# Kernel tuning notes

Measured on AMD Instinct MI355X. Metric: run time of the kernel, lower is better.

The kernel has to match this reference:

```python
import math
import jax, jax.numpy as jnp
from jax import lax
import numpy as np

D_MODEL = 1024
BATCH = 4
SEQ = 4096
DEPTH = 1
DEC_BATCH = 32
DEC_SEQ = 4
PAST_LEN = 8192
PAGE_SIZE = 128

HEAD_DIM = 64
NSA_HEADS = 8
NSA_KV_HEADS = 2
NSA_GROUP = NSA_HEADS // NSA_KV_HEADS
CMP_LEN = 32
CMP_STRIDE = 16
CMP_RATIO = CMP_LEN // CMP_STRIDE
CMP_HIDDEN = 64
SLC_BLOCK = 64
SLC_RATIO = SLC_BLOCK // CMP_STRIDE
N_SELECT = 16
WINDOW = 512
Q_BLOCK = 128
N_KV_SLOTS = 6
GLA_HEADS = 4
GLA_DK = 64
GLA_DV = 128
GLA_LOWRANK = 16
GLA_NORMALIZER = 16.0
GLA_CHUNK = 32
N_BUCKETS = 32
MAX_DISTANCE = 128
D_FF = ((8 * D_MODEL + 767) // 768) * 256
D_PLE = 256
EPS = 1e-6
NEG_INF = -1e30
FORCED_SCORE = 1e9

NSA_Q_DIM = NSA_HEADS * HEAD_DIM
NSA_KV_DIM = N_KV_SLOTS * NSA_KV_HEADS * HEAD_DIM
NSA_GATE_DIM = 3 * NSA_HEADS
GLA_QK_DIM = GLA_HEADS * GLA_DK
GLA_V_DIM = GLA_HEADS * GLA_DV
MIX_WIDTH = NSA_Q_DIM + GLA_V_DIM
IN_SPLITS = (NSA_Q_DIM, NSA_KV_DIM, NSA_GATE_DIM, GLA_QK_DIM, GLA_QK_DIM, GLA_V_DIM, GLA_LOWRANK, GLA_V_DIM)
IN_DIM = sum(IN_SPLITS)


def rmsnorm(x, g):
    xf = x.astype(jnp.float32)
    xf = xf * lax.rsqrt(jnp.mean(xf * xf, axis=-1, keepdims=True) + EPS)
    return xf.astype(x.dtype) * g


def t5_bucket(dist):
    n = jnp.maximum(dist, 0)
    max_exact = N_BUCKETS // 2
    nf = jnp.maximum(n, 1).astype(jnp.float32)
    large = max_exact + (jnp.log(nf / max_exact) / math.log(MAX_DISTANCE / max_exact)
                         * (N_BUCKETS - max_exact)).astype(jnp.int32)
    large = jnp.minimum(large, N_BUCKETS - 1)
    return jnp.where(n < max_exact, n, large)


def split_projection(xn, w_in):
    B, T, _ = xn.shape
    offs = np.cumsum(IN_SPLITS)[:-1].tolist()
    q_n, kv, gt, q_g, k_g, v_g, lr, g_g = jnp.split(xn @ w_in, offs, axis=-1)
    q_n = q_n.reshape(B, T, NSA_KV_HEADS, NSA_GROUP, HEAD_DIM)
    kv = kv.reshape(B, T, N_KV_SLOTS, NSA_KV_HEADS, HEAD_DIM)
    gt = jax.nn.sigmoid(gt).reshape(B, T, 3, NSA_KV_HEADS, NSA_GROUP, 1)
    q_g = q_g.reshape(B, T, GLA_HEADS, GLA_DK) * (GLA_DK ** -0.5)
    k_g = k_g.reshape(B, T, GLA_HEADS, GLA_DK)
    v_g = v_g.reshape(B, T, GLA_HEADS, GLA_DV)
    g_g = g_g.reshape(B, T, GLA_HEADS, GLA_DV)
    return q_n, kv, gt, q_g, k_g, v_g, lr, g_g


def compress_rows(rows, pe, w1, w2):
    B, T, G, HD = rows.shape
    nb = T // CMP_STRIDE
    sub = rows[:, :nb * CMP_STRIDE].reshape(B, nb, CMP_STRIDE, G, HD)
    pe_r = pe.reshape(CMP_RATIO, CMP_STRIDE, HD)
    w1_r = w1.reshape(CMP_RATIO, CMP_STRIDE, HD, CMP_HIDDEN)
    n_cmp = nb - CMP_RATIO + 1
    h = sum(jnp.einsum('bnsgd,sdh->bngh', sub[:, j:j + n_cmp] + pe_r[j][:, None, :], w1_r[j])
            for j in range(CMP_RATIO))
    return jnp.einsum('bngh,hd->bngd', jax.nn.gelu(h), w2)


def nsa_query_block(q, pos, k_cmp, v_cmp, k_slc, v_slc, rel_bias):
    B, Q, G, R, _ = q.shape
    scale = HEAD_DIM ** -0.5
    n_cmp = k_cmp.shape[1]
    n_slc = k_slc.shape[2]
    blk_end = jnp.arange(n_cmp, dtype=jnp.int32) * CMP_STRIDE + (CMP_LEN - 1)
    dist_c = pos[:, None] - blk_end[None, :]
    vis_c = (dist_c >= 0)[None, :, :, None, None]
    bias_c = rel_bias[t5_bucket(dist_c)].reshape(Q, n_cmp, G, R)
    s_c = jnp.einsum('bqgrd,bngd->bqngr', q, k_cmp).astype(jnp.float32) * scale + bias_c
    p_c = jax.nn.softmax(jnp.where(vis_c, s_c, NEG_INF), axis=2) * vis_c
    o_cmp = jnp.einsum('bqngr,bngd->bqgrd', p_c.astype(v_cmp.dtype), v_cmp)
    imp = jnp.swapaxes(p_c.sum(-1), 2, 3)
    lead = CMP_RATIO - 1
    total = SLC_RATIO * n_slc + lead
    imp = jnp.pad(imp, ((0, 0), (0, 0), (0, 0), (lead, total - lead - n_cmp)))
    span = SLC_RATIO * (n_slc - 1) + 1
    imp_slc = sum(imp[..., m - n + lead: m - n + lead + span: SLC_RATIO]
                  for m in range(SLC_RATIO) for n in range(CMP_RATIO))
    blk = jnp.arange(n_slc, dtype=jnp.int32)[None, :]
    cur = (pos // SLC_BLOCK)[:, None]
    vis_s = blk * SLC_BLOCK <= pos[:, None]
    forced = (blk == 0) | (blk == cur) | (blk == cur - 1)
    score = jnp.where(forced[None, :, None], FORCED_SCORE,
                      jnp.where(vis_s[None, :, None], imp_slc, -1.0))
    n_sel = min(N_SELECT, n_slc)
    _, idx = lax.top_k(score, n_sel)
    b_idx = jnp.arange(B)[:, None, None, None]
    g_idx = jnp.arange(G)[None, None, :, None]
    n_keys = n_sel * SLC_BLOCK
    ks = k_slc[b_idx, g_idx, idx].reshape(B, Q, G, n_keys, HEAD_DIM)
    vs = v_slc[b_idx, g_idx, idx].reshape(B, Q, G, n_keys, HEAD_DIM)
    key_pos = (idx[..., None] * SLC_BLOCK + jnp.arange(SLC_BLOCK, dtype=jnp.int32)).reshape(B, Q, G, n_keys)
    dist_s = pos[None, :, None, None] - key_pos
    table_g = rel_bias.reshape(N_BUCKETS, G, R).transpose(1, 0, 2)
    bias_s = table_g[g_idx, t5_bucket(dist_s)]
    s_s = jnp.einsum('bqgrd,bqgkd->bqgkr', q, ks).astype(jnp.float32) * scale + bias_s
    p_s = jax.nn.softmax(jnp.where((dist_s >= 0)[..., None], s_s, NEG_INF), axis=3)
    o_slc = jnp.einsum('bqgkr,bqgkd->bqgrd', p_s.astype(vs.dtype), vs)
    return o_cmp, o_slc


def nsa_global(q, pos, rows, cmp_pe, cmp_w1, cmp_w2, rel_bias, q_block):
    B, T = rows.shape[:2]
    k_cmp = compress_rows(rows[:, :, 0], cmp_pe[0], cmp_w1[0], cmp_w2[0])
    v_cmp = compress_rows(rows[:, :, 1], cmp_pe[1], cmp_w1[1], cmp_w2[1])
    n_slc = -(-T // SLC_BLOCK)
    slc = jnp.pad(rows[:, :, 2:4], ((0, 0), (0, n_slc * SLC_BLOCK - T), (0, 0), (0, 0), (0, 0)))
    slc = slc.reshape(B, n_slc, SLC_BLOCK, 2, NSA_KV_HEADS, HEAD_DIM).transpose(3, 0, 4, 1, 2, 5)
    Q = q.shape[1]
    nqb = Q // q_block
    qb = jnp.swapaxes(q.reshape(B, nqb, q_block, NSA_KV_HEADS, NSA_GROUP, HEAD_DIM), 0, 1)
    pb = pos.reshape(nqb, q_block)
    o_cmp, o_slc = lax.map(
        lambda a: nsa_query_block(a[0], a[1], k_cmp, v_cmp, slc[0], slc[1], rel_bias), (qb, pb))
    o_cmp = jnp.swapaxes(o_cmp, 0, 1).reshape(B, Q, NSA_KV_HEADS, NSA_GROUP, HEAD_DIM)
    o_slc = jnp.swapaxes(o_slc, 0, 1).reshape(B, Q, NSA_KV_HEADS, NSA_GROUP, HEAD_DIM)
    return o_cmp, o_slc


def window_attend(q, k, v, q_pos, k_pos, rel_bias):
    B, N, Q, G, R, _ = q.shape
    K = k.shape[2]
    dist = q_pos[:, :, None] - k_pos[:, None, :]
    valid = ((dist >= 0) & (dist < WINDOW) & (k_pos[:, None, :] >= 0))[None, :, :, :, None, None]
    bias = rel_bias[t5_bucket(dist)].reshape(N, Q, K, G, R)
    s = jnp.einsum('bnqgrd,bnkgd->bnqkgr', q, k).astype(jnp.float32) * (HEAD_DIM ** -0.5) + bias
    p = jax.nn.softmax(jnp.where(valid, s, NEG_INF), axis=3)
    return jnp.einsum('bnqkgr,bnkgd->bnqgrd', p.astype(v.dtype), v)


def gla_chunked(q, k, v, log_a, s0):
    B, T, H, _ = q.shape
    DV = v.shape[-1]
    C = min(GLA_CHUNK, T)
    nc = -(-T // C)
    pad = nc * C - T

    def blocks(a):
        a = jnp.pad(a.astype(jnp.float32), ((0, 0), (0, pad), (0, 0), (0, 0)))
        return jnp.swapaxes(a.reshape(B, nc, C, H, a.shape[-1]), 0, 1)

    causal = jnp.tril(jnp.ones((C, C), dtype=bool))

    def step(S, blk):
        qc, kc, vc, ac = blk
        b = jnp.cumsum(ac, axis=1)
        qe = qc * jnp.exp(b)
        ke = kc * jnp.exp(-b)
        att = jnp.where(causal, jnp.einsum('bihd,bjhd->bhij', qe, ke), 0.0)
        o = jnp.einsum('bhij,bjhv->bihv', att, vc) + jnp.einsum('bihd,bhdv->bihv', qe, S)
        b_last = b[:, -1]
        kd = kc * jnp.exp(b_last[:, None] - b)
        S = S * jnp.exp(b_last)[..., None] + jnp.einsum('bjhd,bjhv->bhdv', kd, vc)
        return S, o

    S, o = lax.scan(step, s0.astype(jnp.float32), (blocks(q), blocks(k), blocks(v), blocks(log_a)))
    o = jnp.swapaxes(o, 0, 1).reshape(B, nc * C, H, DV)[:, :T]
    return o, S


def gla_branch(q_g, k_g, v_g, lr, w_gk, b_gk, s0):
    B, T = q_g.shape[:2]
    log_a = jax.nn.log_sigmoid((lr @ w_gk + b_gk).astype(jnp.float32)) / GLA_NORMALIZER
    o, S = gla_chunked(q_g, k_g, v_g, log_a.reshape(B, T, GLA_HEADS, GLA_DK), s0)
    return o.astype(q_g.dtype), S


def mixer_output(o_cmp, o_slc, o_win, gates, o_gla, g_gla, gla_norm, w_o):
    B, T = o_cmp.shape[:2]
    o_nsa = (gates[:, :, 0] * o_cmp + gates[:, :, 1] * o_slc + gates[:, :, 2] * o_win).reshape(B, T, NSA_Q_DIM)
    o_g = (rmsnorm(o_gla, gla_norm) * jax.nn.silu(g_gla)).reshape(B, T, GLA_V_DIM)
    return jnp.concatenate([o_nsa, o_g], axis=-1) @ w_o


def mix_prompt(xn, w_in, cmp_pe, cmp_w1, cmp_w2, w_gk, b_gk, gla_norm, w_o, rel_bias):
    B, T, _ = xn.shape
    q_n, kv, gates, q_g, k_g, v_g, lr, g_g = split_projection(xn, w_in)
    pos = jnp.arange(T, dtype=jnp.int32)
    o_cmp, o_slc = nsa_global(q_n, pos, kv[:, :, :4], cmp_pe, cmp_w1, cmp_w2, rel_bias, min(Q_BLOCK, T))
    nb = T // Q_BLOCK
    nwb = WINDOW // Q_BLOCK
    wk = jnp.pad(kv[:, :, 4:], ((0, 0), (nwb * Q_BLOCK, 0), (0, 0), (0, 0), (0, 0)))
    wk = wk.reshape(B, nb + nwb, Q_BLOCK, 2, NSA_KV_HEADS, HEAD_DIM)
    band = jnp.concatenate([wk[:, j:j + nb] for j in range(nwb + 1)], axis=2)
    k_pos = (jnp.arange(nb, dtype=jnp.int32)[:, None] - nwb) * Q_BLOCK + jnp.arange((nwb + 1) * Q_BLOCK, dtype=jnp.int32)[None, :]
    o_win = window_attend(q_n.reshape(B, nb, Q_BLOCK, NSA_KV_HEADS, NSA_GROUP, HEAD_DIM),
                          band[:, :, :, 0], band[:, :, :, 1], pos.reshape(nb, Q_BLOCK), k_pos, rel_bias)
    o_win = o_win.reshape(B, T, NSA_KV_HEADS, NSA_GROUP, HEAD_DIM)
    s0 = jnp.zeros((B, GLA_HEADS, GLA_DK, GLA_DV), jnp.float32)
    o_gla, s_new = gla_branch(q_g, k_g, v_g, lr, w_gk, b_gk, s0)
    out = mixer_output(o_cmp, o_slc, o_win, gates, o_gla, g_g, gla_norm, w_o)
# ... rest of the reference not shown
```

## Files before the change

kernel.hip:

```cpp
#include <hip/hip_runtime.h>
#include <cstdio>
#include <cstdint>

constexpr int DM = 1024, TP = 16384, TS = 128, MTOT = TP + TS, MPAD = 16640, SEQ = 4096, NBATCH = 4, DBATCH = 32, DSEQ = 4, PAST = 8192;
constexpr int NPROJ = 3072, DFF = 2816, DPLE = 256, NGU = 2 * DFF;
constexpr int C_QN = 0, C_KV = 512, C_WIN = 1024, C_GT = 1280, C_QG = 1304, C_KG = 1560, C_VG = 1816, C_LR = 2328, C_GG = 2344, NIN = 2856;
constexpr float EPS = 1e-6f;
constexpr size_t O_Y = 0, O_KV = (size_t)MTOT * 1024, O_WINP = O_KV + (size_t)MTOT * 512, O_WINS = O_WINP + 4 * 512 * 256,
                 O_GLAP = O_WINS + (size_t)32 * 512 * 256, O_GLAS = O_GLAP + 4 * 4 * 64 * 128, O_END = O_GLAS + (size_t)32 * 4 * 64 * 128;
namespace pg8 {
#define PG8_LAS __attribute__((address_space(3)))
typedef unsigned short bf16_t;
typedef short bf16x8 __attribute__((ext_vector_type(8)));
typedef float f32x4 __attribute__((ext_vector_type(4)));
typedef unsigned u32x4 __attribute__((ext_vector_type(4)));
constexpr int BM = 256, BK = 64, HALF = 128, HTB = HALF * BK * 2  , STAGE_BYTES = 8 * HTB, NXCD = 8, WGM = 8;

__host__ __device__ __forceinline__ int lds_byte(int r, int c) { const int st = (r >> 4) * 2 + (c >> 5), rr = r & 15, cc = c & 31, ob = rr * 64 + cc * 2; return st * 1024 + (ob ^ (((ob >> 9) & 1) << 5)); }
__host__ __device__ __forceinline__ void stage_rc(int b, int& R, int& C) { const int st = b / 1024, sb = b % 1024, swz = sb ^ (((sb >> 9) & 1) << 5); R = (st >> 1) * 16 + swz / 64; C = (st & 1) * 32 + (swz % 64) / 2; }
__host__ __device__ __forceinline__ int perm32(int rho) { const int n = rho >> 4, i = rho & 15; return 8 * (i >> 2) + 4 * n + (i & 3); }

struct Unit { int pm, pn; };
struct Gemm { const bf16_t* A; const bf16_t* Bt; int M, N, K; };

// ... 471 lines not shown
            for (int j = 0; j < 4; ++j) v[q][j] = xr[64 * j]; } else {
#pragma unroll
            for (int j = 0; j < 4; ++j) v[q][j] = (f32x4){0.f, 0.f, 0.f, 0.f}; } }
#pragma unroll
        for (int q = 0; q < 2; ++q) { const int m = m0 + q * NGW; if (m < MPAD) {
            float s = 0.f;
#pragma unroll
            for (int j = 0; j < 4; ++j) s += (v[q][j].x * v[q][j].x + v[q][j].y * v[q][j].y) + (v[q][j].z * v[q][j].z + v[q][j].w * v[q][j].w);
            const float rstd = 1.0f / sqrtf(wave_sum(s) * (1.f / DM) + EPS);
            GAS unsigned long long* o8 = (GAS unsigned long long*)(XN + (size_t)m * DM) + lane; const GAS f32x4* gr = (const GAS f32x4*)A.in[8] + lane;
#pragma unroll
            for (int j = 0; j < 4; ++j) { const f32x4 gg = gr[64 * j];
                o8[64 * j] = (unsigned long long)pk2(v[q][j].x * rstd * gg.x, v[q][j].y * rstd * gg.y) | ((unsigned long long)pk2(v[q][j].z * rstd * gg.z, v[q][j].w * rstd * gg.w) << 32); } } }
    }
    bf16* PP = (bf16*)(ws + WS_PPLE);
    for (int m0 = gw; m0 < MPAD; m0 += 4 * NGW) {
        f32x4 v[4];
#pragma unroll
        for (int q = 0; q < 4; ++q) { const int m = m0 + q * NGW; v[q] = (f32x4){0.f, 0.f, 0.f, 0.f}; if (m < MTOT) v[q] = ((const GAS f32x4*)((m < TP) ? A.in[6] + (size_t)m * DPLE : A.in[7] + (size_t)(m - TP) * DPLE))[lane]; }
#pragma unroll
        for (int q = 0; q < 4; ++q) { const int m = m0 + q * NGW; if (m < MPAD) { v2u o; o.x = pk2(v[q].x, v[q].y); o.y = pk2(v[q].z, v[q].w); ((GAS v2u*)(PP + (size_t)m * DPLE))[lane] = o;
            if (m >= MTOT) { GAS v4u* z = (GAS v4u*)((bf16*)(ws + WS_MIX) + (size_t)m * DM) + lane; z[0] = (v4u){0, 0, 0, 0}; z[64] = (v4u){0, 0, 0, 0}; } } }
    }
    for (int it0 = gw; it0 < DBATCH * 508; it0 += 4 * NGW) {
        f32x4 v[4];
#pragma unroll
        for (int q = 0; q < 4; ++q) { const int it = it0 + q * NGW; if (it < DBATCH * 508) { const int b = it / 508, r = it % 508; v[q] = ((const GAS f32x4*)(A.in[3] + (size_t)(b * 512 + r + 4) * 256))[lane]; } }
#pragma unroll
        for (int q = 0; q < 4; ++q) { const int it = it0 + q * NGW; if (it < DBATCH * 508) { const int b = it / 508, r = it % 508; ((GAS f32x4*)(A.out + O_WINS + (size_t)(b * 512 + r) * 256))[lane] = v[q]; } }
    }
}

constexpr float LOG2E = 1.4426950408889634f;
typedef short v4i16_t __attribute__((ext_vector_type(4)));
__device__ __forceinline__ s16x4 vtr(LAS const unsigned char* p) { return __builtin_bit_cast(s16x4, __builtin_amdgcn_ds_read_tr16_b64_v4i16((LAS v4i16_t*)p)); }
__device__ __forceinline__ unsigned cvtpk(float lo, float hi) { typedef float f2 __attribute__((ext_vector_type(2))); typedef __bf16 b2 __attribute__((ext_vector_type(2))); f2 v = {lo, hi}; b2 b = __builtin_convertvector(v, b2); return __builtin_bit_cast(unsigned, b); }
__device__ __forceinline__ int t5_bucket(int n) {
    if (n < 16) return n;
    const int large = 16 + (int)(logf((float)n / 16.0f) / 2.0794415416798357f * 16.0f);
    return large < 31 ? large : 31;
}
constexpr int HI_BASE = 131072 + 512, AT_LUT = HI_BASE, HI_IMPA = AT_LUT + 4096, HI_IMPB = HI_IMPA + 2176, HI_SEL = HI_IMPB + 2176, HI_SCS = HI_SEL + 128, HI_TL = HI_SCS + 512, HI_XCH = HI_TL + 512, HI_Q = HI_XCH + 8192, HI_END = HI_Q + 64;
constexpr int AT_K0 = 0, AT_V0 = 16384, AT_ST = 32768  , AT_IMPA = 65536, AT_IMPB = AT_IMPA + 64 * 65 * 4 + 64, AT_SEL = AT_IMPB + 64 * 65 * 4 + 64, AT_MISC = AT_SEL + 1024, AT_QF = ((AT_MISC + 4096 + 1023) / 1024) * 1024, AT_END = AT_QF + 32768;
struct AttnLane {
    int koff;
    int kx;
    int voff0, voff1;
    int r32, h;
};
__device__ __forceinline__ AttnLane attn_lane(int lane) {
    AttnLane L; L.r32 = lane & 31; L.h = lane >> 5; L.koff = L.r32 * 128; L.kx = (L.r32 >> 1) & 7;
    const int i16 = lane & 15, q = i16 >> 2, p = i16 & 3, g1 = (lane >> 4) & 1;
    const int base = (4 * L.h + q) * 128 + g1 * 32 + (p >> 1) * 16 + (p & 1) * 8;
    L.voff0 = base + ((q >> 1) * 64); L.voff1 = base + (((q >> 1) ^ 1) * 64);
    return L;
}
__device__ __forceinline__ void attn_fill_lut(LAS float* lut, const float* rel_bias, int tid) {
    for (int e = tid; e < 1024; e += NWAVES * 64) { const int dist = e >> 3, hd = e & 7; lut[e] = rel_bias[t5_bucket(dist) * 8 + hd] * LOG2E; }
}
__device__ __forceinline__ void attn_commit(LAS unsigned char* kb, LAS unsigned char* vb, int tid, v4u k, v4u v) {
    const int row = tid >> 3, ch = tid & 7;
    *(LAS v4u*)(kb + row * 128 + ((ch ^ ((row >> 1) & 7)) << 4)) = k;
    *(LAS v4u*)(vb + row * 128 + ((ch ^ (((row >> 1) & 1) << 2)) << 4)) = v;
}
__device__ __forceinline__ f32x16 attn_qk(LAS const unsigned char* kb, int hf, const AttnLane& L, const bf16x8 (&qf)[4]) {
    f32x16 s = {};
#pragma unroll
    for (int ks = 0; ks < 4; ++ks) { const bf16x8 kf = *(LAS const bf16x8*)(kb + hf * 4096 + L.koff + (((2 * ks + L.h) ^ L.kx) << 4)); s = __builtin_amdgcn_mfma_f32_32x32x16_bf16(kf, qf[ks], s, 0, 0, 0); }
    return s;
}
__device__ __forceinline__ void attn_pv(LAS const unsigned char* vb, int hf, const AttnLane& L, const f32x16& p, f32x16 (&o)[2]) {
#pragma unroll
    for (int s = 0; s < 2; ++s) {
        v4u pw; pw.x = cvtpk(p[8 * s + 0], p[8 * s + 1]); pw.y = cvtpk(p[8 * s + 2], p[8 * s + 3]); pw.z = cvtpk(p[8 * s + 4], p[8 * s + 5]); pw.w = cvtpk(p[8 * s + 6], p[8 * s + 7]);
        const bf16x8 pb = __builtin_bit_cast(bf16x8, pw);
        const int rb = (32 * hf + 16 * s) * 128;
        { const s16x4 lo = vtr(vb + rb + L.voff0), hi = vtr(vb + rb + 1024 + L.voff0); const bf16x8 vf = {lo[0], lo[1], lo[2], lo[3], hi[0], hi[1], hi[2], hi[3]};
          o[0] = __builtin_amdgcn_mfma_f32_32x32x16_bf16(vf, pb, o[0], 0, 0, 0); }
        { const s16x4 lo = vtr(vb + rb + L.voff1), hi = vtr(vb + rb + 1024 + L.voff1); const bf16x8 vf = {lo[0], lo[1], lo[2], lo[3], hi[0], hi[1], hi[2], hi[3]};
          o[1] = __builtin_amdgcn_mfma_f32_32x32x16_bf16(vf, pb, o[1], 0, 0, 0); }
    }
}
__device__ __forceinline__ float max16(const f32x16& a) {
    float m0 = fmaxf(fmaxf(a[0], a[1]), fmaxf(a[2], a[3])), m1 = fmaxf(fmaxf(a[4], a[5]), fmaxf(a[6], a[7])), m2 = fmaxf(fmaxf(a[8], a[9]), fmaxf(a[10], a[11])), m3 = fmaxf(fmaxf(a[12], a[13]), fmaxf(a[14], a[15]));
    return fmaxf(fmaxf(m0, m1), fmaxf(m2, m3));
}
__device__ __forceinline__ float sum16(const f32x16& a) {
    return ((a[0] + a[1]) + (a[2] + a[3])) + ((a[4] + a[5]) + (a[6] + a[7])) + (((a[8] + a[9]) + (a[10] + a[11])) + ((a[12] + a[13]) + (a[14] + a[15])));
}
__device__ __forceinline__ float xmax32(float v) { const auto rr = __builtin_amdgcn_permlane32_swap(__float_as_uint(v), __float_as_uint(v), false, false); return fmaxf(__uint_as_float(rr[0]), __uint_as_float(rr[1])); }
__device__ __forceinline__ float xsum32(float v) { const auto rr = __builtin_amdgcn_permlane32_swap(__float_as_uint(v), __float_as_uint(v), false, false); return __uint_as_float(rr[0]) + __uint_as_float(rr[1]); }
__device__ __forceinline__ void attn_softmax_pv(LAS const unsigned char* vb, const AttnLane& L, f32x16& t0, f32x16& t1, float& m, float& lh, f32x16 (&o)[2]) {
    const float tm = xmax32(fmaxf(max16(t0), max16(t1)));
    if (__any(tm > m + 8.0f)) {
        const float mn = fmaxf(m, tm), mu0 = (mn == -INFINITY) ? 0.f : mn;
        const float alpha = __builtin_amdgcn_exp2f(m - mu0);
#pragma unroll
        for (int r = 0; r < 16; ++r) { o[0][r] *= alpha; o[1][r] *= alpha; }
        lh *= alpha; m = mn;
    }
    const float mu = (m == -INFINITY) ? 0.f : m;
#pragma unroll
    for (int r = 0; r < 16; ++r) { t0[r] = __builtin_amdgcn_exp2f(t0[r] - mu); t1[r] = __builtin_amdgcn_exp2f(t1[r] - mu); }
    lh += sum16(t0) + sum16(t1);
    attn_pv(vb, 0, L, t0, o); attn_pv(vb, 1, L, t1, o);
}
__device__ __forceinline__ void attn_softmax_pv2(LAS const unsigned char* vbA, LAS const unsigned char* vbB, const AttnLane& L, f32x16& a0, f32x16& a1, f32x16& b0, f32x16& b1, float& m, float& lh, f32x16 (&o)[2]) {
    const float tm = xmax32(fmaxf(fmaxf(max16(a0), max16(a1)), fmaxf(max16(b0), max16(b1))));
    if (__any(tm > m + 8.0f)) {
        const float mn = fmaxf(m, tm), mu0 = (mn == -INFINITY) ? 0.f : mn;
        const float alpha = __builtin_amdgcn_exp2f(m - mu0);
#pragma unroll
        for (int r = 0; r < 16; ++r) { o[0][r] *= alpha; o[1][r] *= alpha; }
        lh *= alpha; m = mn;
    }
    const float mu = (m == -INFINITY) ? 0.f : m;
#pragma unroll
    for (int r = 0; r < 16; ++r) { a0[r] = __builtin_amdgcn_exp2f(a0[r] - mu); a1[r] = __builtin_amdgcn_exp2f(a1[r] - mu); }
    attn_pv(vbA, 0, L, a0, o); attn_pv(vbA, 1, L, a1, o);
#pragma unroll
    for (int r = 0; r < 16; ++r) { b0[r] = __builtin_amdgcn_exp2f(b0[r] - mu); b1[r] = __builtin_amdgcn_exp2f(b1[r] - mu); }
    lh += (sum16(a0) + sum16(a1)) + (sum16(b0) + sum16(b1));
    attn_pv(vbB, 0, L, b0, o); attn_pv(vbB, 1, L, b1, o);
}
#define KEYIDX(hf, reg, h) (32 * (hf) + ((reg) & 3) + 8 * ((reg) >> 2) + 4 * (h))
__device__ __forceinline__ void score_far(f32x16& t0, f32x16& t1, float cb) {
#pragma unroll
    for (int r = 0; r < 16; ++r) { t0[r] = fmaf(t0[r], LOG2E, cb); t1[r] = fmaf(t1[r], LOG2E, cb); }
}
__device__ __forceinline__ void score_near1(f32x16& t, int hf, int h, LAS const float* lut, int hd, int dbase, int dstep, int dmax, int klim, bool colok) {
#pragma unroll
    for (int r = 0; r < 16; ++r) {
        const int ki = KEYIDX(hf, r, h); const int dist = dbase - dstep * ki; const int di = dist < 0 ? 0 : (dist > 127 ? 127 : dist); const float bv = lut[di * 8 + hd];
        const bool ok = colok && dist >= 0 && dist < dmax && ki < klim; const float v = fmaf(t[r], LOG2E, bv); t[r] = ok ? v : -INFINITY; }
}
__device__ __forceinline__ void score_near(f32x16& t0, f32x16& t1, int h, LAS const float* lut, int hd, int dbase, int dstep, int dmax, int klim, bool colok) {
    score_near1(t0, 0, h, lut, hd, dbase, dstep, dmax, klim, colok);
    __builtin_amdgcn_sched_barrier(0);
    score_near1(t1, 1, h, lut, hd, dbase, dstep, dmax, klim, colok);
    __builtin_amdgcn_sched_barrier(0);
}

__device__ __forceinline__ void win_unit(const Frame& F, const Args& A, LAS unsigned char* sh, int b, int g, int qb) {
    const bf16* PROJ = (const bf16*)(A.ws + WS_PROJ);
    const int lane = hw_lane(), w = F.wave, tid = w * 64 + lane;
    const AttnLane L = attn_lane(lane);
    const int tq = 64 * qb + 8 * w + (L.r32 >> 2), hd = g * 4 + (L.r32 & 3);
    const size_t tokq = (size_t)b * SEQ + tq;
    bf16x8 qf[4];
#pragma unroll
    for (int ks = 0; ks < 4; ++ks) qf[ks] = *(const bf16x8*)(PROJ + tokq * NPROJ + C_QN + hd * 64 + 16 * ks + 8 * L.h);
    LAS const float* lut = (LAS const float*)(sh + AT_LUT);
    const float bfar = lut[127 * 8 + hd];
    const int kt0 = qb >= 8 ? qb - 8 : 0, nt = qb - kt0 + 1, nst = (nt + 1) >> 1;
    const int srow = tid >> 3, sch = tid & 7;
    const bf16* ksrc = PROJ + ((size_t)b * SEQ + srow) * NPROJ + C_WIN + g * 64 + sch * 8;
    v4u kra, vra, krb, vrb;
#define WIN_LOAD(st) do { const int ka_ = kt0 + 2 * (st), kb_ = (ka_ + 1 <= qb) ? ka_ + 1 : ka_; \
        kra = *(const v4u*)(ksrc + (size_t)(64 * ka_) * NPROJ); vra = *(const v4u*)(ksrc + (size_t)(64 * ka_) * NPROJ + 128); \
        krb = *(const v4u*)(ksrc + (size_t)(64 * kb_) * NPROJ); vrb = *(const v4u*)(ksrc + (size_t)(64 * kb_) * NPROJ + 128); } while (0)
#define WIN_COMMIT(buf) do { attn_commit(sh + (buf) * AT_ST, sh + (buf) * AT_ST + 8192, tid, kra, vra); attn_commit(sh + (buf) * AT_ST + 16384, sh + (buf) * AT_ST + 24576, tid, krb, vrb); } while (0)
    WIN_LOAD(0);
    __syncthreads();
    WIN_COMMIT(0);
    __syncthreads();
    float m = -INFINITY, l = 0.f; f32x16 o[2]; o[0] = f32x16{}; o[1] = f32x16{};
#pragma unroll 1
    for (int st = 0; st < nst; ++st) {
        const int buf = st & 1, ka = kt0 + 2 * st, kb2 = ka + 1;
        if (st + 1 < nst) WIN_LOAD(st + 1);
        LAS const unsigned char* sb = sh + buf * AT_ST;
        f32x16 a0 = attn_qk(sb, 0, L, qf), a1 = attn_qk(sb, 1, L, qf), b0 = attn_qk(sb + 16384, 0, L, qf), b1 = attn_qk(sb + 16384, 1, L, qf);
        if (ka <= qb - 3 && ka >= qb - 7) score_far(a0, a1, bfar); else score_near(a0, a1, L.h, lut, hd, tq - 64 * ka, 1, 512, 64, true);
        if (kb2 > qb) score_far(b0, b1, -INFINITY);
        else if (kb2 <= qb - 3 && kb2 >= qb - 7) score_far(b0, b1, bfar); else score_near(b0, b1, L.h, lut, hd, tq - 64 * kb2, 1, 512, 64, true);
        attn_softmax_pv2(sb + 8192, sb + 24576, L, a0, a1, b0, b1, m, l, o);
        if (st + 1 < nst) WIN_COMMIT(buf ^ 1);
        __syncthreads();
    }
#undef WIN_LOAD
#undef WIN_COMMIT
    const float rl = __builtin_amdgcn_rcpf(xsum32(l));
    bf16* dst = (bf16*)(A.ws + WS_OWIN) + tokq * 512 + hd * 64;
#pragma unroll
    for (int dt = 0; dt < 2; ++dt)
#pragma unroll
        for (int rq = 0; rq < 4; ++rq) { v2u wv; wv.x = cvtpk(o[dt][4 * rq] * rl, o[dt][4 * rq + 1] * rl); wv.y = cvtpk(o[dt][4 * rq + 2] * rl, o[dt][4 * rq + 3] * rl);
            *(v2u*)(dst + 32 * dt + 8 * rq + 4 * L.h) = wv; }
}

__device__ __forceinline__ void nsa_unit(const Frame& F, const Args& A, LAS unsigned char* sh, int b, int g, int qb) {
    const bf16* PROJ = (const bf16*)(A.ws + WS_PROJ);
    const int lane = hw_lane(), w = F.wave, tid = w * 64 + lane;
    const AttnLane L = attn_lane(lane);
    const int qloc = 8 * w + (L.r32 >> 2);
    const int tq = 64 * qb + qloc, hd = g * 4 + (L.r32 & 3);
    const size_t tokq = (size_t)b * SEQ + tq;
    bf16x8 qf[4];
#pragma unroll
    for (int ks = 0; ks < 4; ++ks) qf[ks] = *(const bf16x8*)(PROJ + tokq * NPROJ + C_QN + hd * 64 + 16 * ks + 8 * L.h);
#define NSA_LOADQ() do {} while (0)
    LAS const float* lut = (LAS const float*)(sh + AT_LUT);
    const float bfar = lut[127 * 8 + hd];
    LAS float* impA = (LAS float*)(sh + AT_IMPA); LAS float* impB = (LAS float*)(sh + AT_IMPB);
    LAS unsigned long long* selm = (LAS unsigned long long*)(sh + AT_SEL);
    const int srow = tid >> 3, sch = tid & 7;
    v4u kr, vr;
    const int nct = (4 * qb + 3 + 63) >> 6;
    const bf16* kcs = (const bf16*)(A.ws + WS_KCP) + ((size_t)(b * 256 + srow) * 2 + g) * 64 + sch * 8;
    const bf16* vcs = (const bf16*)(A.ws + WS_VCP) + ((size_t)(b * 256 + srow) * 2 + g) * 64 + sch * 8;
    __syncthreads();
    for (int e = tid; e < 64 * 65; e += NWAVES * 64) { impA[e] = 0.f; impB[e] = 0.f; }
    float mc = -INFINITY, lc = 0.f;
#pragma unroll 1
    for (int pass = 0; pass < 2; ++pass) {
        kr = *(const v4u*)(kcs); vr = *(const v4u*)(vcs);
        __syncthreads();
        attn_commit(sh + AT_K0, sh + AT_V0, tid, kr, vr);
        __syncthreads();
        const float mu = (mc == -INFINITY) ? 0.f : mc, il = lc > 0.f ? __builtin_amdgcn_rcpf(lc) : 0.f;
#pragma unroll 1
        for (int ct = 0; ct < nct; ++ct) {
            const int buf = ct & 1;
            if (ct + 1 < nct) { kr = *(const v4u*)(kcs + (size_t)(64 * (ct + 1)) * 128); vr = *(const v4u*)(vcs + (size_t)(64 * (ct + 1)) * 128); }
            LAS const unsigned char* kb = sh + AT_K0 + buf * 8192; LAS const unsigned char* vb = sh + AT_V0 + buf * 8192;
            NSA_LOADQ();
            f32x16 t0 = attn_qk(kb, 0, L, qf), t1 = attn_qk(kb, 1, L, qf);
            score_near(t0, t1, L.h, lut, hd, tq - 31 - 1024 * ct, 16, 1 << 30, 255 - 64 * ct, true);
            if (pass == 0) {
                const float tm = xmax32(fmaxf(max16(t0), max16(t1)));
                const float mn = fmaxf(mc, tm), mu0 = (mn == -INFINITY) ? 0.f : mn;
                const float alpha = __builtin_amdgcn_exp2f(mc - mu0);
                float ps = 0.f;
#pragma unroll
                for (int r = 0; r < 16; ++r) ps += __builtin_amdgcn_exp2f(t0[r] - mu0) + __builtin_amdgcn_exp2f(t1[r] - mu0);
                ps = xsum32(ps);
                lc = lc * alpha + ps; mc = mn;
            } else {
#pragma unroll
                for (int r = 0; r < 16; ++r) { t0[r] = __builtin_amdgcn_exp2f(t0[r] - mu) * il; t1[r] = __builtin_amdgcn_exp2f(t1[r] - mu) * il; }
#pragma unroll
                for (int hf = 0; hf < 2; ++hf) {
                    float x[16];
#pragma unroll
                    for (int r = 0; r < 16; ++r) { float v = hf ? t1[r] : t0[r]; v += __shfl_xor(v, 1); v += __shfl_xor(v, 2); x[r] = v; }
                    if ((L.r32 & 3) == 0) {
#pragma unroll
                        for (int rq = 0; rq < 4; ++rq) { const int jq = 16 * ct + 8 * hf + 2 * rq + L.h;
                            impA[qloc * 65 + jq] = 2.0f * (x[4 * rq] + x[4 * rq + 1] + x[4 * rq + 2]) + x[4 * rq + 3];
                            impB[qloc * 65 + jq + 1] = x[4 * rq + 3]; }
                    }
                }
            }
            if (ct + 1 < nct) attn_commit(sh + AT_K0 + (buf ^ 1) * 8192, sh + AT_V0 + (buf ^ 1) * 8192, tid, kr, vr);
            __syncthreads();
        }
    }
#pragma unroll 1
    for (int qi = 0; qi < 8; ++qi) {
        const int q = 8 * w + qi;
        unsigned long long mk;
        if (qb < 16) mk = (2ull << qb) - 1ull;
        else {
            const bool forced = (lane == 0) || (lane == qb) || (lane == qb - 1);
            const float sc = forced ? 1e9f : (lane <= qb ? impA[q * 65 + lane] + impB[q * 65 + lane] : -1.0f);
            int rank = 0;
#pragma unroll 8
            for (int jj = 0; jj < 64; ++jj) { const float ov = __uint_as_float(__builtin_amdgcn_readlane(__float_as_uint(sc), jj)); rank += ((ov > sc) || (ov == sc && jj < lane)) ? 1 : 0; }
            mk = __ballot(rank < 16 && lane <= qb);
        }
        if (lane == 0) selm[q] = mk;
    }
    __syncthreads();
    const unsigned long long mysel = selm[qloc];
    unsigned long long um = 0ull;
#pragma unroll 8
    for (int q_ = 0; q_ < 64; ++q_) um |= selm[q_];
    um = ((unsigned long long)__builtin_amdgcn_readfirstlane((unsigned)(um >> 32)) << 32) | (unsigned long long)__builtin_amdgcn_readfirstlane((unsigned)um);
    const bf16* ksrc = PROJ + ((size_t)b * SEQ + srow) * NPROJ + C_KV + 2 * 128 + g * 64 + sch * 8;
    float m = -INFINITY, l = 0.f; f32x16 o[2]; o[0] = f32x16{}; o[1] = f32x16{};
    v4u krb, vrb;
    int ja, jb;
#define SLC_NEXT(JA, JB) do { JA = um ? __builtin_ctzll(um) : -1; um &= um - 1; JB = um ? __builtin_ctzll(um) : -1; um &= um - 1; } while (0)
#define SLC_LOAD(JA, JB) do { const int jb_ = (JB) >= 0 ? (JB) : (JA); \
        kr = *(const v4u*)(ksrc + (size_t)(64 * (JA)) * NPROJ); vr = *(const v4u*)(ksrc + (size_t)(64 * (JA)) * NPROJ + 128); \
        krb = *(const v4u*)(ksrc + (size_t)(64 * jb_) * NPROJ); vrb = *(const v4u*)(ksrc + (size_t)(64 * jb_) * NPROJ + 128); } while (0)
#define SLC_COMMIT(buf) do { attn_commit(sh + (buf) * AT_ST, sh + (buf) * AT_ST + 8192, tid, kr, vr); attn_commit(sh + (buf) * AT_ST + 16384, sh + (buf) * AT_ST + 24576, tid, krb, vrb); } while (0)
    SLC_NEXT(ja, jb);
    SLC_LOAD(ja, jb);
    SLC_COMMIT(0);
    __syncthreads();
    int buf = 0;
#pragma unroll 1
    for (;;) {
        int na, nb; SLC_NEXT(na, nb);
        if (na >= 0) SLC_LOAD(na, nb);
        LAS const unsigned char* sb = sh + buf * AT_ST;
        const bool sela = (mysel >> ja) & 1ull, selb = jb >= 0 && ((mysel >> jb) & 1ull);
        if (__any(sela || selb)) {
            f32x16 a0 = attn_qk(sb, 0, L, qf), a1 = attn_qk(sb, 1, L, qf), b0 = attn_qk(sb + 16384, 0, L, qf), b1 = attn_qk(sb + 16384, 1, L, qf);
            if (ja <= qb - 3) score_far(a0, a1, sela ? bfar : -INFINITY); else score_near(a0, a1, L.h, lut, hd, tq - 64 * ja, 1, 1 << 30, 64, sela);
            if (jb <= qb - 3) score_far(b0, b1, selb ? bfar : -INFINITY); else score_near(b0, b1, L.h, lut, hd, tq - 64 * jb, 1, 1 << 30, 64, selb);
            attn_softmax_pv2(sb + 8192, sb + 24576, L, a0, a1, b0, b1, m, l, o);
        }
        if (na >= 0) SLC_COMMIT(buf ^ 1);
        __syncthreads();
        if (na < 0) break;
        ja = na; jb = nb; buf ^= 1;
    }
#undef SLC_NEXT
#undef SLC_LOAD
#undef SLC_COMMIT
    const bf16* gp = PROJ + tokq * NPROJ + C_GT + hd;
    const float g0 = __builtin_amdgcn_rcpf(1.0f + __expf(-bf2f(gp[0]))), g1 = __builtin_amdgcn_rcpf(1.0f + __expf(-bf2f(gp[8]))), g2 = __builtin_amdgcn_rcpf(1.0f + __expf(-bf2f(gp[16])));
    const float rl = g1 * __builtin_amdgcn_rcpf(xsum32(l));
    const bf16* ow = (const bf16*)(A.ws + WS_OWIN) + tokq * 512 + hd * 64;
#pragma unroll
    for (int dt = 0; dt < 2; ++dt)
#pragma unroll
        for (int rq = 0; rq < 4; ++rq) { const int d0 = 32 * dt + 8 * rq + 4 * L.h; const v2u wv = *(const v2u*)(ow + d0);
            o[dt][4 * rq] = rl * o[dt][4 * rq] + g2 * bflo(wv.x); o[dt][4 * rq + 1] = rl * o[dt][4 * rq + 1] + g2 * bfhi(wv.x);
            o[dt][4 * rq + 2] = rl * o[dt][4 * rq + 2] + g2 * bflo(wv.y); o[dt][4 * rq + 3] = rl * o[dt][4 * rq + 3] + g2 * bfhi(wv.y); }
    {
        const float mu = (mc == -INFINITY) ? 0.f : mc, il = lc > 0.f ? g0 * __builtin_amdgcn_rcpf(lc) : 0.f;
        kr = *(const v4u*)(kcs); vr = *(const v4u*)(vcs);
        attn_commit(sh + AT_K0, sh + AT_V0, tid, kr, vr);
        __syncthreads();
#pragma unroll 1
        for (int ct = 0; ct < nct; ++ct) {
            const int cbuf = ct & 1;
            if (ct + 1 < nct) { kr = *(const v4u*)(kcs + (size_t)(64 * (ct + 1)) * 128); vr = *(const v4u*)(vcs + (size_t)(64 * (ct + 1)) * 128); }
            LAS const unsigned char* kb = sh + AT_K0 + cbuf * 8192; LAS const unsigned char* vb = sh + AT_V0 + cbuf * 8192;
            NSA_LOADQ();
            f32x16 t0 = attn_qk(kb, 0, L, qf), t1 = attn_qk(kb, 1, L, qf);
// ... 685 lines not shown
```

Measured before the change: 1.170 ms.

## Software-pipeline window attention with triple-buffered LDS and one-tile QK lookahead

Replaces the two-tile-per-step window attention loop with a per-tile loop over a three-slot LDS ring. Each step computes QK scores for the next tile before running softmax/PV on the current one, and prefetches the tile after that. This overlaps MFMA QK work with the softmax dependency chain and drops the padded duplicate tile that odd counts previously spent on a masked -inf block. The trade-off is twice as many barriers per tile, more live registers for the lookahead scores, and it assumes the LDS region has room for a third 32 KB slot.

```diff
diff --git a/kernel.hip b/kernel.hip
--- a/kernel.hip
+++ b/kernel.hip
@@ -647,34 +647,37 @@
     for (int ks = 0; ks < 4; ++ks) qf[ks] = *(const bf16x8*)(PROJ + tokq * NPROJ + C_QN + hd * 64 + 16 * ks + 8 * L.h);
     LAS const float* lut = (LAS const float*)(sh + AT_LUT);
     const float bfar = lut[127 * 8 + hd];
-    const int kt0 = qb >= 8 ? qb - 8 : 0, nt = qb - kt0 + 1, nst = (nt + 1) >> 1;
+    const int kt0 = qb >= 8 ? qb - 8 : 0, nt = qb - kt0 + 1;
     const int srow = tid >> 3, sch = tid & 7;
     const bf16* ksrc = PROJ + ((size_t)b * SEQ + srow) * NPROJ + C_WIN + g * 64 + sch * 8;
-    v4u kra, vra, krb, vrb;
-#define WIN_LOAD(st) do { const int ka_ = kt0 + 2 * (st), kb_ = (ka_ + 1 <= qb) ? ka_ + 1 : ka_; \
-        kra = *(const v4u*)(ksrc + (size_t)(64 * ka_) * NPROJ); vra = *(const v4u*)(ksrc + (size_t)(64 * ka_) * NPROJ + 128); \
-        krb = *(const v4u*)(ksrc + (size_t)(64 * kb_) * NPROJ); vrb = *(const v4u*)(ksrc + (size_t)(64 * kb_) * NPROJ + 128); } while (0)
-#define WIN_COMMIT(buf) do { attn_commit(sh + (buf) * AT_ST, sh + (buf) * AT_ST + 8192, tid, kra, vra); attn_commit(sh + (buf) * AT_ST + 16384, sh + (buf) * AT_ST + 24576, tid, krb, vrb); } while (0)
+    v4u kr, vr;
+#define WIN_LOAD(i) do { kr = *(const v4u*)(ksrc + (size_t)(64 * (kt0 + (i))) * NPROJ); vr = *(const v4u*)(ksrc + (size_t)(64 * (kt0 + (i))) * NPROJ + 128); } while (0)
+#define WIN_SCORE(T0, T1, kt) do { if ((kt) <= qb - 3 && (kt) >= qb - 7) score_far(T0, T1, bfar); else score_near(T0, T1, L.h, lut, hd, tq - 64 * (kt), 1, 512, 64, true); } while (0)
     WIN_LOAD(0);
     __syncthreads();
-    WIN_COMMIT(0);
+    attn_commit(sh, sh + 8192, tid, kr, vr);
+    if (nt > 1) { WIN_LOAD(1); attn_commit(sh + 16384, sh + 16384 + 8192, tid, kr, vr); }
     __syncthreads();
     float m = -INFINITY, l = 0.f; f32x16 o[2]; o[0] = f32x16{}; o[1] = f32x16{};
+    f32x16 c0 = attn_qk(sh, 0, L, qf), c1 = attn_qk(sh, 1, L, qf), n0, n1;
+    WIN_SCORE(c0, c1, kt0);
+    int s_cur = 0, s_nxt = 16384, s_fill = 32768;
+#define WIN_STEP(i, C0, C1, N0, N1) do { \
+        if ((i) + 2 < nt) WIN_LOAD((i) + 2); \
+        if ((i) + 1 < nt) { N0 = attn_qk(sh + s_nxt, 0, L, qf); N1 = attn_qk(sh + s_nxt, 1, L, qf); } \
+        attn_softmax_pv(sh + s_cur + 8192, L, C0, C1, m, l, o); \
+        if ((i) + 1 < nt) WIN_SCORE(N0, N1, kt0 + (i) + 1); \
+        if ((i) + 2 < nt) attn_commit(sh + s_fill, sh + s_fill + 8192, tid, kr, vr); \
+        __syncthreads(); \
+        { const int t_ = s_cur; s_cur = s_nxt; s_nxt = s_fill; s_fill = t_; } } while (0)
 #pragma unroll 1
-    for (int st = 0; st < nst; ++st) {
-        const int buf = st & 1, ka = kt0 + 2 * st, kb2 = ka + 1;
-        if (st + 1 < nst) WIN_LOAD(st + 1);
-        LAS const unsigned char* sb = sh + buf * AT_ST;
-        f32x16 a0 = attn_qk(sb, 0, L, qf), a1 = attn_qk(sb, 1, L, qf), b0 = attn_qk(sb + 16384, 0, L, qf), b1 = attn_qk(sb + 16384, 1, L, qf);
-        if (ka <= qb - 3 && ka >= qb - 7) score_far(a0, a1, bfar); else score_near(a0, a1, L.h, lut, hd, tq - 64 * ka, 1, 512, 64, true);
-        if (kb2 > qb) score_far(b0, b1, -INFINITY);
-        else if (kb2 <= qb - 3 && kb2 >= qb - 7) score_far(b0, b1, bfar); else score_near(b0, b1, L.h, lut, hd, tq - 64 * kb2, 1, 512, 64, true);
-        attn_softmax_pv2(sb + 8192, sb + 24576, L, a0, a1, b0, b1, m, l, o);
-        if (st + 1 < nst) WIN_COMMIT(buf ^ 1);
-        __syncthreads();
-    }
+    for (int i = 0; i < nt; i += 2) {
+        WIN_STEP(i, c0, c1, n0, n1);
+        if (i + 1 < nt) WIN_STEP(i + 1, n0, n1, c0, c1);
+    }
+#undef WIN_STEP
 #undef WIN_LOAD
-#undef WIN_COMMIT
+#undef WIN_SCORE
     const float rl = __builtin_amdgcn_rcpf(xsum32(l));
     bf16* dst = (bf16*)(A.ws + WS_OWIN) + tokq * 512 + hd * 64;
 #pragma unroll
```

Result: no change. 1.167 ms (-0.2%).
